# Optimization experiments

Measured on AMD Instinct MI355X. Metric: run time of the kernel, lower is better.

The kernel has to match this reference:

```python
"""Hybrid bidirectional encoder block (1 layer) with adaLN conditioning.

Per layer (pre-RMSNorm, adaLN shift/scale/gate from the per-sequence vector c):
  1. half-step SwiGLU FFN (macaron, residual weight 1/2)
  2. parallel head-group token mixing: ONE combined input projection whose columns
     are partitioned between
       A) short gated convolution group: y = B * conv3(C * x_in), centred depthwise conv
       B) bidirectional RWKV-7 time mixing group: forward + backward generalized
          delta-rule scans with data-dependent vector decay and in-context learning rate,
          separate decay / learning-rate parameters per direction, summed,
     outputs concatenated over head groups into ONE output projection
  3. half-step SwiGLU FFN (macaron, residual weight 1/2)
then a final adaLN-modulated RMSNorm.

Inputs: x (BATCH, SEQ, D_MODEL) float32, c (BATCH, D_MODEL) float32, plus weights.
Output: (BATCH, SEQ, D_MODEL).
"""
import jax, jax.numpy as jnp
from jax import lax

D_MODEL = 1024
BATCH = 4
SEQ = 8192
DEPTH = 1

D_MIX = D_MODEL
D_CONV = D_MIX // 2
CONV_WIDTH = 3
D_RWKV = D_MIX - D_CONV
RWKV_HEAD = 64
RWKV_HEADS = D_RWKV // RWKV_HEAD
DECAY_LORA = 64
AAA_LORA = 64
GATE_LORA = 128
N_DIR = 2
D_FF = 2816
N_LAYER_MOD = 9
RMS_EPS = 1e-6
GN_EPS = 64e-5
L2_EPS = 1e-12
MACARON = 0.5
RWKV_COLS = 3 * D_RWKV + DECAY_LORA + AAA_LORA + GATE_LORA
W_IN_COLS = 3 * D_CONV + RWKV_COLS


def rmsnorm(x, g):
    xf = x.astype(jnp.float32)
    y = xf * lax.rsqrt(jnp.mean(xf * xf, axis=-1, keepdims=True) + RMS_EPS)
    return (y * g.astype(jnp.float32)).astype(x.dtype)


def modulate(x, g, shift, scale):
    return rmsnorm(x, g) * (1.0 + scale[:, None, :]) + shift[:, None, :]


def swiglu(h, w_gate, w_up, w_down):
    a = jnp.einsum('btd,df->btf', h, w_gate)
    b = jnp.einsum('btd,df->btf', h, w_up)
    return jnp.einsum('btf,fd->btd', jax.nn.silu(a) * b, w_down)


def short_conv(u, conv_w, conv_b):
    C = u.shape[-1]
    rhs = conv_w.reshape(CONV_WIDTH, 1, C)
    pad = (CONV_WIDTH - 1) // 2
    y = lax.conv_general_dilated(u, rhs, window_strides=(1,), padding=((pad, pad),),
                                 dimension_numbers=('NWC', 'WIO', 'NWC'),
                                 feature_group_count=C)
    return y + conv_b


def centred_token_shift(u, mu):
    prev = jnp.pad(u, ((0, 0), (1, 0), (0, 0)))[:, :-1]
    nxt = jnp.pad(u, ((0, 0), (0, 1), (0, 0)))[:, 1:]
    return u + mu * (0.5 * (prev + nxt) - u)


def _heads(t):
    return t.reshape(t.shape[:-1] + (RWKV_HEADS, RWKV_HEAD))


def _dir_shared(t):
    s = jnp.stack([t, jnp.flip(t, axis=1)], axis=0)
    return jnp.moveaxis(s, 2, 0)


def _dir_own(t):
    s = jnp.stack([t[0], jnp.flip(t[1], axis=1)], axis=0)
    return jnp.moveaxis(s, 2, 0)


def _rwkv7_step(S, inp):
    r_t, w_t, k_t, v_t, kk_t, kka_t = inp
    sa = jnp.einsum('dbhvk,dbhk->dbhv', S, kk_t)
    S = (S * w_t[..., None, :] - sa[..., None] * kka_t[..., None, :]
         + v_t[..., None] * k_t[..., None, :])
    y = jnp.einsum('dbhvk,dbhk->dbhv', S, r_t)
    return S, y


def rwkv7_bidir(u, mu, w0, w_up, a0, a_up, g_up, k_k, k_a, r_k, gn_w, gn_b):
    f32 = jnp.float32
    Bsz, T, _ = u.shape
    u = centred_token_shift(u, mu)
    s1, s2, s3 = D_RWKV, 2 * D_RWKV, 3 * D_RWKV
    s4, s5 = s3 + DECAY_LORA, s3 + DECAY_LORA + AAA_LORA
    r, k, v, xw, xa, xg = jnp.split(u, [s1, s2, s3, s4, s5], axis=-1)
    r, k, v = r.astype(f32), k.astype(f32), v.astype(f32)
    z = w0.astype(f32)[:, None, None, :] + jnp.einsum(
        'btl,dlc->dbtc', jnp.tanh(xw), w_up).astype(f32)
    w = jnp.exp(-jnp.exp(-jax.nn.softplus(-z) - 0.5))
    a = jax.nn.sigmoid(a0.astype(f32)[:, None, None, :] + jnp.einsum(
        'btl,dlc->dbtc', xa, a_up).astype(f32))
    g = jnp.einsum('btl,lc->btc', jax.nn.sigmoid(xg), g_up).astype(f32)
    kk = _heads(k * k_k.astype(f32))
    kk = kk * lax.rsqrt(jnp.sum(kk * kk, axis=-1, keepdims=True) + L2_EPS)
    k_d = k[None] * (1.0 + (a - 1.0) * k_a.astype(f32))
    a_h, k_dh = _heads(a), _heads(k_d)
    r_h, v_h = _heads(r), _heads(v)
    xs = (_dir_shared(r_h), _dir_own(_heads(w)), _dir_own(k_dh), _dir_shared(v_h),
          _dir_shared(kk), _dir_own(kk[None] * a_h))
    S0 = jnp.zeros((N_DIR, Bsz, RWKV_HEADS, RWKV_HEAD, RWKV_HEAD), f32)
    _, ys = lax.scan(_rwkv7_step, S0, xs)
    ys = jnp.moveaxis(ys, 0, 2)
    y = ys[0] + jnp.flip(ys[1], axis=1)
    mean = jnp.mean(y, axis=-1, keepdims=True)
    var = jnp.mean(jnp.square(y - mean), axis=-1, keepdims=True)
    y = ((y - mean) * lax.rsqrt(var + GN_EPS)).reshape(Bsz, T, D_RWKV)
    y = y * gn_w.astype(f32) + gn_b.astype(f32)
    bonus = jnp.sum(r_h[None] * k_dh * _heads(r_k.astype(f32)), axis=(0, -1))[..., None] * v_h
    y = (y + bonus.reshape(Bsz, T, D_RWKV)) * g
    return y.astype(u.dtype)


def setup_inputs(seed: int = 0) -> dict:
    key = jax.random.key(seed)
    ks = iter(jax.random.split(key, 40))
    nrm = lambda shape, s: jax.random.normal(next(ks), shape, jnp.float32) * s
    L, D, F = DEPTH, D_MODEL, D_FF
    gain = lambda shape: 1.0 + nrm(shape, 0.02)
    return {
        "x": nrm((BATCH, SEQ, D), 1.0),
        "c": nrm((BATCH, D), 1.0),
        "ada_w": nrm((L, D, N_LAYER_MOD * D), 0.5 * D ** -0.5),
        "ada_b": nrm((L, N_LAYER_MOD * D), 0.02),
        "ffn1_norm": gain((L, D)),
        "ffn1_w_gate": nrm((L, D, F), D ** -0.5),
        "ffn1_w_up": nrm((L, D, F), D ** -0.5),
        "ffn1_w_down": nrm((L, F, D), F ** -0.5),
        "mix_norm": gain((L, D)),
        "w_in": nrm((L, D, W_IN_COLS), D ** -0.5),
        "conv_w": nrm((L, CONV_WIDTH, D_CONV), CONV_WIDTH ** -0.5),
        "conv_b": nrm((L, D_CONV), 0.02),
        "rwkv_mu": jax.random.uniform(next(ks), (L, RWKV_COLS), jnp.float32),
        "rwkv_w0": jax.random.uniform(next(ks), (L, N_DIR, D_RWKV), jnp.float32, -6.0, 1.0),
        "rwkv_w_up": nrm((L, N_DIR, DECAY_LORA, D_RWKV), 0.1 * DECAY_LORA ** -0.5),
        "rwkv_a0": nrm((L, N_DIR, D_RWKV), 0.1),
        "rwkv_a_up": nrm((L, N_DIR, AAA_LORA, D_RWKV), 0.1 * AAA_LORA ** -0.5),
        "rwkv_g_up": nrm((L, GATE_LORA, D_RWKV), GATE_LORA ** -0.5),
        "rwkv_k_k": 0.85 + nrm((L, D_RWKV), 0.02),
        "rwkv_k_a": 1.0 + nrm((L, D_RWKV), 0.02),
        "rwkv_r_k": nrm((L, D_RWKV), 0.1),
        "rwkv_gn_w": gain((L, D_RWKV)),
        "rwkv_gn_b": nrm((L, D_RWKV), 0.02),
        "w_out": nrm((L, D_MIX, D), D_MIX ** -0.5),
        "ffn2_norm": gain((L, D)),
        "ffn2_w_gate": nrm((L, D, F), D ** -0.5),
        "ffn2_w_up": nrm((L, D, F), D ** -0.5),
        "ffn2_w_down": nrm((L, F, D), F ** -0.5),
        "final_ada_w": nrm((D, 2 * D), 0.5 * D ** -0.5),
        "final_ada_b": nrm((2 * D,), 0.02),
        "final_norm": gain((D,)),
    }


def reference(x, c, ada_w, ada_b, ffn1_norm, ffn1_w_gate, ffn1_w_up, ffn1_w_down,
              mix_norm, w_in, conv_w, conv_b, rwkv_mu, rwkv_w0, rwkv_w_up, rwkv_a0,
              rwkv_a_up, rwkv_g_up, rwkv_k_k, rwkv_k_a, rwkv_r_k, rwkv_gn_w, rwkv_gn_b,
              w_out, ffn2_norm, ffn2_w_gate, ffn2_w_up, ffn2_w_down,
              final_ada_w, final_ada_b, final_norm):
    c_act = jax.nn.silu(c)
    for l in range(DEPTH):
        mod = jnp.einsum('bd,dm->bm', c_act, ada_w[l]) + ada_b[l]
        sh1, sc1, gt1, sh2, sc2, gt2, sh3, sc3, gt3 = jnp.split(mod, N_LAYER_MOD, axis=-1)
        h = modulate(x, ffn1_norm[l], sh1, sc1)
        x = x + MACARON * gt1[:, None, :] * swiglu(h, ffn1_w_gate[l], ffn1_w_up[l], ffn1_w_down[l])
        h = modulate(x, mix_norm[l], sh2, sc2)
        proj = jnp.einsum('btd,dk->btk', h, w_in[l])
        cb, cc, cx, ru = jnp.split(proj, [D_CONV, 2 * D_CONV, 3 * D_CONV], axis=-1)
        y_conv = cb * short_conv(cc * cx, conv_w[l], conv_b[l])
        y_rwkv = rwkv7_bidir(ru, rwkv_mu[l], rwkv_w0[l], rwkv_w_up[l], rwkv_a0[l],
                             rwkv_a_up[l], rwkv_g_up[l], rwkv_k_k[l], rwkv_k_a[l],
                             rwkv_r_k[l], rwkv_gn_w[l], rwkv_gn_b[l])
        y = jnp.einsum('btk,kd->btd', jnp.concatenate([y_conv, y_rwkv], axis=-1), w_out[l])
        x = x + gt2[:, None, :] * y
        h = modulate(x, ffn2_norm[l], sh3, sc3)
        x = x + MACARON * gt3[:, None, :] * swiglu(h, ffn2_w_gate[l], ffn2_w_up[l], ffn2_w_down[l])
    fmod = jnp.einsum('bd,dm->bm', c_act, final_ada_w) + final_ada_b
    fsh, fsc = jnp.split(fmod, 2, axis=-1)
    return modulate(x, final_norm, fsh, fsc)
```

## Files before the change

kernel.hip:

```cpp
#include <hip/hip_runtime.h>
#include <hip/hip_cooperative_groups.h>
#include <cstdio>
namespace cg = cooperative_groups;
namespace pg8 {
#define PG8_LAS __attribute__((address_space(3)))
typedef unsigned short bf16_t;
typedef short bf16x8 __attribute__((ext_vector_type(8)));
typedef float f32x4 __attribute__((ext_vector_type(4)));
typedef unsigned u32x4 __attribute__((ext_vector_type(4)));
constexpr int BM = 256, BK = 64, HALF = 128, HTB = HALF * BK * 2  , STAGE_BYTES = 8 * HTB, NXCD = 8, WGM = 8;

__host__ __device__ __forceinline__ int lds_byte(int r, int c) { const int st = (r >> 4) * 2 + (c >> 5), rr = r & 15, cc = c & 31, ob = rr * 64 + cc * 2; return st * 1024 + (ob ^ (((ob >> 9) & 1) << 5)); }
__host__ __device__ __forceinline__ void stage_rc(int b, int& R, int& C) { const int st = b / 1024, sb = b % 1024, swz = sb ^ (((sb >> 9) & 1) << 5); R = (st >> 1) * 16 + swz / 64; C = (st & 1) * 32 + (swz % 64) / 2; }
__host__ __device__ __forceinline__ int perm32(int rho) { const int n = rho >> 4, i = rho & 15; return 8 * (i >> 2) + 4 * n + (i & 3); }

struct Unit { int pm, pn; };
struct Gemm { const bf16_t* A; const bf16_t* Bt; int M, N, K; };

struct StaticOrder {
    int nM, nN, nwg, G, c;
    __host__ __device__ void init(int M, int N, int G_, int c_) { nM = M / BM; nN = N / BM; nwg = nM * nN; G = G_; c = c_; }
    __host__ __device__ bool next(int i, Unit& u) const {
        const long L = (long)i * G + c; if (L >= nwg) return false;
        int wgid = (int)L; { const int q = nwg / NXCD, r = nwg % NXCD, xcd = wgid % NXCD, off = wgid / NXCD; wgid = (xcd < r ? xcd * (q + 1) : r * (q + 1) + (xcd - r) * q) + off; }
// ... 316 lines not shown
            bf16_t* dst; int row;
            switch (job) {
                case 0: dst = (bf16_t*)(ws + WS_WGU1); row = 256 * (n >> 7) + (n & 127); break;
                case 1: dst = (bf16_t*)(ws + WS_WGU1); row = 256 * (n >> 7) + 128 + (n & 127); break;
                case 2: dst = (bf16_t*)(ws + WS_WD1); row = n; break;
                case 3: dst = (bf16_t*)(ws + WS_WGU2); row = 256 * (n >> 7) + (n & 127); break;
                case 4: dst = (bf16_t*)(ws + WS_WGU2); row = 256 * (n >> 7) + 128 + (n & 127); break;
                case 5: dst = (bf16_t*)(ws + WS_WD2); row = n; break;
                case 6: if (n < 1536) { dst = (bf16_t*)(ws + WS_WINC); row = n; } else { dst = (bf16_t*)(ws + WS_WINR); row = n - 1536; } break;
                default: dst = (bf16_t*)(ws + WS_WOUT); row = n; break;
            }
            float f[8];
#pragma unroll
            for (int q = 0; q < 8; ++q) f[q] = tile[(k8 + q) * 65 + nl];
            *(u32x4*)(dst + (size_t)row * K + kt * 64 + k8) = pack8_bf(f);
        }
        __syncthreads();
    }
    {
        bf16_t* WL = (bf16_t*)(ws + WS_WLORA);
        const float* w_up = p.in[14]; const float* a_up = p.in[16]; const float* g_up = p.in[17];
        for (int idx = blockIdx.x * NTHREADS + tid; idx < 2560 * 256; idx += gridDim.x * NTHREADS) {
            const int n = idx % 2560, k = idx / 2560;
            float val = 0.f;
            if (n < 1024) { const int d = n >> 9, c = n & 511; if (k < 64) val = w_up[(size_t)(d * 64 + k) * 512 + c]; }
            else if (n < 2048) { const int n2 = n - 1024, d = n2 >> 9, c = n2 & 511; if (k >= 64 && k < 128) val = a_up[(size_t)(d * 64 + k - 64) * 512 + c]; }
            else { const int c = n - 2048; if (k >= 128) val = g_up[(size_t)(k - 128) * 512 + c]; }
            WL[(size_t)n * 256 + k] = (bf16_t)(pk_bf16(val, val) & 0xffffu);
        }
    }
}

template <bool FINAL>
__device__ __forceinline__ void modulate_phase(const float* X, const float* gvec, const float* shift, const float* scale, int mod_ld, bf16_t* outH, float* outF, const int tid,
                                               const bf16_t* delta = nullptr, const float* dgate = nullptr) {
    const int lane = tid & 63, wid = tid >> 6;
    const int gw = blockIdx.x * 8 + wid, nw = gridDim.x * 8;
    f32x4 g4[4];
#pragma unroll
    for (int i = 0; i < 4; ++i) g4[i] = *(const f32x4*)(gvec + i * 256 + lane * 4);
    f32x4 x4[4], xn[4];
    if (gw < M_) {
#pragma unroll
        for (int i = 0; i < 4; ++i) x4[i] = *(const f32x4*)(X + (size_t)gw * 1024 + i * 256 + lane * 4);
    }
    for (int row = gw; row < M_; row += nw) {
        const int b = row >> 13;
        f32x4 sc4[4], sh4[4], gt[4]; u32x2 dw[4];
#pragma unroll
        for (int i = 0; i < 4; ++i) {
            sc4[i] = *(const f32x4*)(scale + (size_t)b * mod_ld + i * 256 + lane * 4);
            sh4[i] = *(const f32x4*)(shift + (size_t)b * mod_ld + i * 256 + lane * 4);
            if (FINAL) { dw[i] = *(const u32x2*)(delta + (size_t)row * 1024 + i * 256 + lane * 4); gt[i] = *(const f32x4*)(dgate + (size_t)b * 9216 + i * 256 + lane * 4); }
        }
        const int nrow = row + nw;
        if (nrow < M_) {
#pragma unroll
            for (int i = 0; i < 4; ++i) xn[i] = *(const f32x4*)(X + (size_t)nrow * 1024 + i * 256 + lane * 4);
        }
        float ss = 0.f;
#pragma unroll
        for (int i = 0; i < 4; ++i) {
            if (FINAL) x4[i] += (gt[i] * 0.5f) * (f32x4){bf_lo(dw[i].x), bf_hi(dw[i].x), bf_lo(dw[i].y), bf_hi(dw[i].y)};
            ss += x4[i][0] * x4[i][0] + x4[i][1] * x4[i][1] + x4[i][2] * x4[i][2] + x4[i][3] * x4[i][3];
        }
        ss = wave_sum64(ss);
        const float rstd = __builtin_amdgcn_rsqf(ss * (1.0f / 1024.0f) + 1e-6f);
#pragma unroll
        for (int i = 0; i < 4; ++i) {
            const f32x4 y = (x4[i] * rstd) * g4[i] * (sc4[i] + 1.0f) + sh4[i];
            if (FINAL) *(f32x4*)(outF + (size_t)row * 1024 + i * 256 + lane * 4) = y;
            else { u32x2 w; w.x = pk_bf16(y[0], y[1]); w.y = pk_bf16(y[2], y[3]); *(u32x2*)(outH + (size_t)row * 1024 + i * 256 + lane * 4) = w; }
        }
#pragma unroll
        for (int i = 0; i < 4; ++i) x4[i] = xn[i];
    }
}

__device__ __forceinline__ void prep_phase(const Params& p, const int tid) {
    const int lane = tid & 63, wid = tid >> 6;
    const int gw = blockIdx.x * 8 + wid, nw = gridDim.x * 8;
    unsigned char* ws = p.ws;
    const int c0 = lane * 8;
    {
        const bf16_t* PC = (const bf16_t*)(ws + WS_PROJC);
        bf16_t* YM = (bf16_t*)(ws + WS_YMIX);
        float cw0[8], cw1[8], cw2[8], cbv[8];
#pragma unroll
        for (int q = 0; q < 8; ++q) { cw0[q] = p.in[10][c0 + q]; cw1[q] = p.in[10][512 + c0 + q]; cw2[q] = p.in[10][1024 + c0 + q]; cbv[q] = p.in[11][c0 + q]; }
        for (int task = gw; task < M_ / 16; task += nw) {
            const int t0 = task * 16, tl0 = t0 & (T_ - 1);
            float up[8], uc[8], un[8], a[8], b[8];
            if (tl0 == 0) {
#pragma unroll
                for (int q = 0; q < 8; ++q) up[q] = 0.f;
            } else {
                load8_bf(PC + (size_t)(t0 - 1) * 1536 + 512 + c0, a); load8_bf(PC + (size_t)(t0 - 1) * 1536 + 1024 + c0, b);
#pragma unroll
                for (int q = 0; q < 8; ++q) up[q] = a[q] * b[q];
            }
            load8_bf(PC + (size_t)t0 * 1536 + 512 + c0, a); load8_bf(PC + (size_t)t0 * 1536 + 1024 + c0, b);
#pragma unroll
            for (int q = 0; q < 8; ++q) uc[q] = a[q] * b[q];
            for (int i = 0; i < 16; ++i) {
                const int tok = t0 + i;
                if (tl0 + i + 1 < T_) {
                    load8_bf(PC + (size_t)(tok + 1) * 1536 + 512 + c0, a); load8_bf(PC + (size_t)(tok + 1) * 1536 + 1024 + c0, b);
#pragma unroll
                    for (int q = 0; q < 8; ++q) un[q] = a[q] * b[q];
                } else {
#pragma unroll
                    for (int q = 0; q < 8; ++q) un[q] = 0.f;
                }
                float cbr[8], y[8];
                load8_bf(PC + (size_t)tok * 1536 + c0, cbr);
#pragma unroll
                for (int q = 0; q < 8; ++q) y[q] = cbr[q] * (cw0[q] * up[q] + cw1[q] * uc[q] + cw2[q] * un[q] + cbv[q]);
                *(u32x4*)(YM + (size_t)tok * 1024 + c0) = pack8_bf(y);
#pragma unroll
                for (int q = 0; q < 8; ++q) { up[q] = uc[q]; uc[q] = un[q]; }
            }
        }
    }
    {
        const bf16_t* PR = (const bf16_t*)(ws + WS_PROJR);
        bf16_t* Ro = (bf16_t*)(ws + WS_R); bf16_t* Ko = (bf16_t*)(ws + WS_K); bf16_t* Vo = (bf16_t*)(ws + WS_V); bf16_t* KKo = (bf16_t*)(ws + WS_KK); bf16_t* APo = (bf16_t*)(ws + WS_AP);
        const float* mu = p.in[12]; const float* k_k = p.in[18];
        float mur[8], muk[8], muv[8], mus[4], kkw[8];
#pragma unroll
        for (int q = 0; q < 8; ++q) { mur[q] = mu[c0 + q]; muk[q] = mu[512 + c0 + q]; muv[q] = mu[1024 + c0 + q]; kkw[q] = k_k[c0 + q]; }
#pragma unroll
        for (int q = 0; q < 4; ++q) mus[q] = mu[1536 + lane * 4 + q];
        for (int task = gw; task < M_ / 16; task += nw) {
            const int t0 = task * 16, tl0 = t0 & (T_ - 1);
            float pr[8], pk[8], pv[8], ps[4], cr[8], ck[8], cv[8], cs[4], nr[8], nk[8], nv[8], ns[4];
            if (tl0 == 0) {
#pragma unroll
                for (int q = 0; q < 8; ++q) { pr[q] = 0.f; pk[q] = 0.f; pv[q] = 0.f; }
#pragma unroll
                for (int q = 0; q < 4; ++q) ps[q] = 0.f;
            } else {
                const bf16_t* b = PR + (size_t)(t0 - 1) * 1792;
                load8_bf(b + c0, pr); load8_bf(b + 512 + c0, pk); load8_bf(b + 1024 + c0, pv);
                const u32x2 w = *(const u32x2*)(b + 1536 + lane * 4); ps[0] = bf_lo(w.x); ps[1] = bf_hi(w.x); ps[2] = bf_lo(w.y); ps[3] = bf_hi(w.y);
            }
            {
                const bf16_t* b = PR + (size_t)t0 * 1792;
                load8_bf(b + c0, cr); load8_bf(b + 512 + c0, ck); load8_bf(b + 1024 + c0, cv);
                const u32x2 w = *(const u32x2*)(b + 1536 + lane * 4); cs[0] = bf_lo(w.x); cs[1] = bf_hi(w.x); cs[2] = bf_lo(w.y); cs[3] = bf_hi(w.y);
            }
            for (int i = 0; i < 16; ++i) {
                const int tok = t0 + i;
                if (tl0 + i + 1 < T_) {
                    const bf16_t* b = PR + (size_t)(tok + 1) * 1792;
                    load8_bf(b + c0, nr); load8_bf(b + 512 + c0, nk); load8_bf(b + 1024 + c0, nv);
                    const u32x2 w = *(const u32x2*)(b + 1536 + lane * 4); ns[0] = bf_lo(w.x); ns[1] = bf_hi(w.x); ns[2] = bf_lo(w.y); ns[3] = bf_hi(w.y);
                } else {
#pragma unroll
                    for (int q = 0; q < 8; ++q) { nr[q] = 0.f; nk[q] = 0.f; nv[q] = 0.f; }
#pragma unroll
                    for (int q = 0; q < 4; ++q) ns[q] = 0.f;
                }
                float rs[8], ks[8], vs[8], kkv[8], ss = 0.f;
#pragma unroll
                for (int q = 0; q < 8; ++q) {
                    rs[q] = cr[q] + mur[q] * (0.5f * (pr[q] + nr[q]) - cr[q]);
                    ks[q] = ck[q] + muk[q] * (0.5f * (pk[q] + nk[q]) - ck[q]);
                    vs[q] = cv[q] + muv[q] * (0.5f * (pv[q] + nv[q]) - cv[q]);
                    kkv[q] = ks[q] * kkw[q]; ss += kkv[q] * kkv[q];
                }
                ss = sum8(ss);
                const float rn = __builtin_amdgcn_rsqf(ss + 1e-12f);
#pragma unroll
                for (int q = 0; q < 8; ++q) kkv[q] *= rn;
                *(u32x4*)(Ro + (size_t)tok * 512 + c0) = pack8_bf(rs);
                *(u32x4*)(Ko + (size_t)tok * 512 + c0) = pack8_bf(ks);
                *(u32x4*)(Vo + (size_t)tok * 512 + c0) = pack8_bf(vs);
                *(u32x4*)(KKo + (size_t)tok * 512 + c0) = pack8_bf(kkv);
                float sv[4];
#pragma unroll
                for (int q = 0; q < 4; ++q) {
                    const float s = cs[q] + mus[q] * (0.5f * (ps[q] + ns[q]) - cs[q]);
                    const float th = 2.0f * sigm(2.0f * s) - 1.0f, sg = sigm(s);
                    sv[q] = lane < 16 ? th : (lane < 32 ? s : sg);
                }
                { u32x2 w; w.x = pk_bf16(sv[0], sv[1]); w.y = pk_bf16(sv[2], sv[3]); *(u32x2*)(APo + (size_t)tok * 256 + lane * 4) = w; }
#pragma unroll
                for (int q = 0; q < 8; ++q) { pr[q] = cr[q]; pk[q] = ck[q]; pv[q] = cv[q]; cr[q] = nr[q]; ck[q] = nk[q]; cv[q] = nv[q]; }
#pragma unroll
                for (int q = 0; q < 4; ++q) { ps[q] = cs[q]; cs[q] = ns[q]; }
            }
        }
    }
}

typedef float f32x2 __attribute__((ext_vector_type(2)));
template <int CTRL> __device__ __forceinline__ float dpp_add(float x) { return x + __int_as_float(__builtin_amdgcn_update_dpp(0, __float_as_int(x), CTRL, 0xf, 0xf, false)); }
__device__ __forceinline__ float allsum16(float x) { x = dpp_add<0x121>(x); x = dpp_add<0x122>(x); x = dpp_add<0x124>(x); x = dpp_add<0x128>(x); return x; }
#define SCAN_BAR() asm volatile("s_waitcnt lgkmcnt(0)\n\ts_barrier" ::: "memory")
constexpr int SC_STEP = 1536, SC_CH = 32, SC_BUF = SC_STEP * SC_CH, SC_NCH = T_ / SC_CH;
struct ScanOps { f32x4 W, KK, KKA, KD, WR, VC; };
template <int S> __device__ __forceinline__ void scan_ld(ScanOps& o, const unsigned bp, const unsigned vp) {
    asm volatile("ds_read_b128 %0, %1 offset:%2" : "=v"(o.KK) : "v"(bp), "n"(S * SC_STEP + 256));
    asm volatile("ds_read_b128 %0, %1 offset:%2" : "=v"(o.WR) : "v"(bp), "n"(S * SC_STEP + 1024));
    asm volatile("ds_read_b128 %0, %1 offset:%2" : "=v"(o.VC) : "v"(vp), "n"(S * SC_STEP));
    asm volatile("ds_read_b128 %0, %1 offset:%2" : "=v"(o.W) : "v"(bp), "n"(S * SC_STEP));
    asm volatile("ds_read_b128 %0, %1 offset:%2" : "=v"(o.KD) : "v"(bp), "n"(S * SC_STEP + 768));
    asm volatile("ds_read_b128 %0, %1 offset:%2" : "=v"(o.KKA) : "v"(bp), "n"(S * SC_STEP + 512));
}
template <int N> __device__ __forceinline__ void scan_wait(ScanOps& o) {
    asm volatile("s_waitcnt lgkmcnt(%6)" : "+v"(o.W), "+v"(o.KK), "+v"(o.KKA), "+v"(o.KD), "+v"(o.WR), "+v"(o.VC) : "n"(N));
}
__device__ __forceinline__ float scan_step(f32x2& s01, f32x2& s23, const ScanOps& o) {
    const float v = o.VC[0];
    f32x2 pa = s01 * (f32x2){o.KK[0], o.KK[1]}; pa = s23 * (f32x2){o.KK[2], o.KK[3]} + pa;
    f32x2 pb = s01 * (f32x2){o.WR[0], o.WR[1]} + (f32x2){o.VC[2], o.VC[3]}; pb = s23 * (f32x2){o.WR[2], o.WR[3]} + pb;
    float sa = pa[0] + pa[1], pp = pb[0] + pb[1];
    f32x2 t01 = s01 * (f32x2){o.W[0], o.W[1]};
    sa = dpp_add<0x121>(sa); pp = dpp_add<0x121>(pp);
    f32x2 t23 = s23 * (f32x2){o.W[2], o.W[3]};
    sa = dpp_add<0x122>(sa); pp = dpp_add<0x122>(pp);
    t01 = (f32x2){o.KD[0], o.KD[1]} * (f32x2){v, v} + t01;
    sa = dpp_add<0x124>(sa); pp = dpp_add<0x124>(pp);
    t23 = (f32x2){o.KD[2], o.KD[3]} * (f32x2){v, v} + t23;
    sa = dpp_add<0x128>(sa); pp = dpp_add<0x128>(pp);
    const f32x2 nsa = {-sa, -sa};
    s01 = (f32x2){o.KKA[0], o.KKA[1]} * nsa + t01; s23 = (f32x2){o.KKA[2], o.KKA[3]} * nsa + t23;
    return __builtin_fmaf(-sa, o.VC[1], pp);
}
template <int S> __device__ __forceinline__ void scan_pair(f32x2& s01, f32x2& s23, float& ybuf, ScanOps& A, ScanOps& B, const unsigned bp, const unsigned vp, const int j,
                                                          bf16_t* const yrow, const long ystep) {
    scan_ld<S + 1>(B, bp, vp);
    scan_wait<6>(A);
    const float y0 = scan_step(s01, s23, A);
    ybuf = (j == (S & 15)) ? y0 : ybuf;
    if constexpr (S + 2 < SC_CH) { scan_ld<S + 2>(A, bp, vp); scan_wait<6>(B); } else { scan_wait<0>(B); }
    const float y1 = scan_step(s01, s23, B);
    ybuf = (j == ((S + 1) & 15)) ? y1 : ybuf;
    if constexpr (((S + 2) & 15) == 0) yrow[(long)((S + 2) / 16 - 1) * 16 * ystep] = (bf16_t)(pk_bf16(ybuf, ybuf) & 0xffffu);
    if constexpr (S + 2 < SC_CH) scan_pair<S + 2>(s01, s23, ybuf, A, B, bp, vp, j, yrow, ystep);
}

__device__ __forceinline__ void scan_phase(const Params& p, LAS unsigned char* lds, const int tid) {
    const int lane = tid & 63, wid = __builtin_amdgcn_readfirstlane(tid >> 6);
    unsigned char* ws = p.ws;
    const bf16_t* Rg = (const bf16_t*)(ws + WS_R); const bf16_t* Kg = (const bf16_t*)(ws + WS_K); const bf16_t* Vg = (const bf16_t*)(ws + WS_V); const bf16_t* KKg = (const bf16_t*)(ws + WS_KK);
    for (int unit = blockIdx.x; unit < 256; unit += gridDim.x) {
        const int xcd = unit & 7, jj = unit >> 3, seq = xcd * 8 + (jj >> 2), rg = jj & 3;
        const int dir = seq >> 5, b = (seq >> 3) & 3, h = seq & 7;
        const size_t tokbase = (size_t)b * T_; const int ch0 = h * 64;
        const bf16_t* DWg = (const bf16_t*)(ws + WS_OUT5 + (size_t)dir * SZ_TOK512);
        const bf16_t* AAg = (const bf16_t*)(ws + WS_OUT5 + (size_t)(2 + dir) * SZ_TOK512);
        bf16_t* YSg = (bf16_t*)(ws + (dir ? WS_YS1 : WS_YS0));
        if (wid >= 4) {
            const int pt = tid - 256, sl = pt >> 4, kq = pt & 15;
            const f32x4 ka4 = *(const f32x4*)(p.in[19] + ch0 + 4 * kq);
            u32x2 rr[2], kr[2], kkr[2], ar[2], dr[2]; unsigned short vr[2];
#define SC_LOAD(c) do { _Pragma("unroll") for (int e = 0; e < 2; ++e) { const int s = (c) * SC_CH + sl + 16 * e; const int t = dir ? (T_ - 1 - s) : s; \
                const size_t o = (tokbase + t) * 512 + ch0 + 4 * kq; \
                rr[e] = *(const u32x2*)(Rg + o); kr[e] = *(const u32x2*)(Kg + o); kkr[e] = *(const u32x2*)(KKg + o); ar[e] = *(const u32x2*)(AAg + o); dr[e] = *(const u32x2*)(DWg + o); \
                vr[e] = Vg[(tokbase + t) * 512 + ch0 + rg * 16 + kq]; } } while (0)
#define SC_CONV(bufi) do { _Pragma("unroll") for (int e = 0; e < 2; ++e) { LAS unsigned char* bp = lds + (bufi) * SC_BUF + (sl + 16 * e) * SC_STEP; \
                const f32x4 r4 = {bf_lo(rr[e].x), bf_hi(rr[e].x), bf_lo(rr[e].y), bf_hi(rr[e].y)}; \
                const f32x4 k4 = {bf_lo(kr[e].x), bf_hi(kr[e].x), bf_lo(kr[e].y), bf_hi(kr[e].y)}; \
                const f32x4 q4 = {bf_lo(kkr[e].x), bf_hi(kkr[e].x), bf_lo(kkr[e].y), bf_hi(kkr[e].y)}; \
                const f32x4 a4 = {h_lo(ar[e].x), h_hi(ar[e].x), h_lo(ar[e].y), h_hi(ar[e].y)}; \
                f32x4 w4; w4[0] = __builtin_amdgcn_exp2f(-h_lo(dr[e].x)); w4[1] = __builtin_amdgcn_exp2f(-h_hi(dr[e].x)); w4[2] = __builtin_amdgcn_exp2f(-h_lo(dr[e].y)); w4[3] = __builtin_amdgcn_exp2f(-h_hi(dr[e].y)); \
                const f32x4 kka4 = q4 * a4, kd4 = k4 * ((a4 - 1.0f) * ka4 + 1.0f), wr4 = w4 * r4; \
                const f32x4 c1v = kka4 * r4, c2v = kd4 * r4; \
                float c1 = (c1v[0] + c1v[1]) + (c1v[2] + c1v[3]), c2 = (c2v[0] + c2v[1]) + (c2v[2] + c2v[3]); \
                c1 = allsum16(c1); c2 = allsum16(c2); \
                const float vv = __uint_as_float((unsigned)vr[e] << 16); \
                *(LAS f32x4*)(bp + 16 * kq) = w4; *(LAS f32x4*)(bp + 256 + 16 * kq) = q4; *(LAS f32x4*)(bp + 512 + 16 * kq) = kka4; *(LAS f32x4*)(bp + 768 + 16 * kq) = kd4; *(LAS f32x4*)(bp + 1024 + 16 * kq) = wr4; \
                *(LAS f32x4*)(bp + 1280 + 16 * kq) = (f32x4){vv, c1, vv * c2 * 0.0625f, 0.f}; } } while (0)
            SC_LOAD(0); SC_CONV(0); SC_LOAD(1);
            SCAN_BAR();
            for (int c = 0; c < SC_NCH; ++c) {
                if (c + 1 < SC_NCH) { SC_CONV((c + 1) & 1); }
                if (c + 2 < SC_NCH) { SC_LOAD(c + 2); }
                SCAN_BAR();
            }
#undef SC_LOAD
#undef SC_CONV
        } else {
            const int j = lane & 15, rr_ = lane >> 4, row = rg * 16 + wid * 4 + rr_;
            f32x2 s01 = {0.f, 0.f}, s23 = {0.f, 0.f};
            float ybuf = 0.f;
            const unsigned lbase = (unsigned)(size_t)lds;
            const long ystep = dir ? -512 : 512;
            SCAN_BAR();
            for (int c = 0; c < SC_NCH; ++c) {
                const unsigned cb = lbase + (c & 1) * SC_BUF;
                const unsigned bp = cb + 16 * j, vp = cb + 1280 + 16 * (wid * 4 + rr_);
                const int sg = c * SC_CH + j; const int t = dir ? (T_ - 1 - sg) : sg;
                bf16_t* const yrow = YSg + (tokbase + t) * 512 + ch0 + row;
                ScanOps A, B;
                scan_ld<0>(A, bp, vp);
                scan_pair<0>(s01, s23, ybuf, A, B, bp, vp, j, yrow, ystep);
                SCAN_BAR();
            }
        }
    }
}

__device__ __forceinline__ void combine_phase(const Params& p, const int tid) {
    const int lane = tid & 63, wid = tid >> 6;
    const int gw = blockIdx.x * 8 + wid, nw = gridDim.x * 8;
    unsigned char* ws = p.ws;
    const int c0 = lane * 8;
    const bf16_t* Y0 = (const bf16_t*)(ws + WS_YS0); const bf16_t* Y1 = (const bf16_t*)(ws + WS_YS1);
    const bf16_t* Rg = (const bf16_t*)(ws + WS_R); const bf16_t* Kg = (const bf16_t*)(ws + WS_K); const bf16_t* Vg = (const bf16_t*)(ws + WS_V);
    const bf16_t* A0 = (const bf16_t*)(ws + WS_OUT5 + 2 * SZ_TOK512); const bf16_t* A1 = (const bf16_t*)(ws + WS_OUT5 + 3 * SZ_TOK512); const bf16_t* Gg = (const bf16_t*)(ws + WS_OUT5 + 4 * SZ_TOK512);
    bf16_t* YM = (bf16_t*)(ws + WS_YMIX);
    float gnw[8], gnb[8], rk[8], ka[8];
#pragma unroll
    for (int q = 0; q < 8; ++q) { gnw[q] = p.in[21][c0 + q]; gnb[q] = p.in[22][c0 + q]; rk[q] = p.in[20][c0 + q]; ka[q] = p.in[19][c0 + q]; }
    u32x4 cur[8], nxt[8];
#define CMB_LOAD(dst, tk) do { const size_t o_ = (size_t)(tk) * 512 + c0; dst[0] = *(const u32x4*)(Y0 + o_); dst[1] = *(const u32x4*)(Y1 + o_); dst[2] = *(const u32x4*)(Rg + o_); dst[3] = *(const u32x4*)(Kg + o_); \
        dst[4] = *(const u32x4*)(Vg + o_); dst[5] = *(const u32x4*)(Gg + o_); dst[6] = *(const u32x4*)(A0 + o_); dst[7] = *(const u32x4*)(A1 + o_); } while (0)
    if (gw < M_) CMB_LOAD(cur, gw);
    for (int tok = gw; tok < M_; tok += nw) {
        if (tok + nw < M_) CMB_LOAD(nxt, tok + nw);
        float y0[8], y1[8], r[8], k[8], v[8], a0[8], a1[8], g[8];
        unpack8_bf(cur[0], y0); unpack8_bf(cur[1], y1); unpack8_bf(cur[2], r); unpack8_bf(cur[3], k); unpack8_bf(cur[4], v); unpack8_bf(cur[5], g);
        unpack8_h(cur[6], a0); unpack8_h(cur[7], a1);
        float y[8], s = 0.f, bs = 0.f;
#pragma unroll
        for (int q = 0; q < 8; ++q) { y[q] = y0[q] + y1[q]; s += y[q]; bs += r[q] * k[q] * rk[q] * (2.0f + (a0[q] + a1[q] - 2.0f) * ka[q]); }
        s = sum8(s); bs = sum8(bs);
        const float mean = s * (1.0f / 64.0f);
        float qv = 0.f;
#pragma unroll
        for (int q = 0; q < 8; ++q) { y[q] -= mean; qv += y[q] * y[q]; }
        qv = sum8(qv);
        const float rstd = __builtin_amdgcn_rsqf(qv * (1.0f / 64.0f) + 64e-5f);
        float o8[8];
#pragma unroll
        for (int q = 0; q < 8; ++q) o8[q] = ((y[q] * rstd) * gnw[q] + gnb[q] + bs * v[q]) * g[q];
        *(u32x4*)(YM + (size_t)tok * 1024 + 512 + c0) = pack8_bf(o8);
#pragma unroll
        for (int q = 0; q < 8; ++q) cur[q] = nxt[q];
    }
#undef CMB_LOAD
}

#define XB_TMO      128
#define XB_XCNT(j)  (256  + 64 * (j))
#define XB_XSUB(j)  (1280 + 64 * (j))
#define XB_XGEN(j)  (2304 + 64 * (j))
#define XB_TOP      3328
#define XB_TOPGEN   3392
#define XCD_BAR_WORDS 3456
#define XB_SPIN_CAP (1u << 18)

__device__ __forceinline__ unsigned xb_ld(unsigned* p)              { return __hip_atomic_load(p, __ATOMIC_RELAXED, __HIP_MEMORY_SCOPE_AGENT); }
__device__ __forceinline__ unsigned xb_add(unsigned* p, unsigned v) { return __hip_atomic_fetch_add(p, v, __ATOMIC_RELAXED, __HIP_MEMORY_SCOPE_AGENT); }
__device__ __forceinline__ unsigned xb_xcc_id() { return (unsigned)__builtin_amdgcn_s_getreg((3 << 11) | 20) & 0xFu; }
#define XB_SPIN(cond, bar) do { unsigned _sp = 0; while (cond) { __builtin_amdgcn_s_sleep(1); \
    if ((++_sp & 255u) == 0u) { if (xb_ld(&(bar)[XB_TMO])) break; if (_sp > XB_SPIN_CAP) { atomicAdd(&(bar)[XB_TMO], 1u); break; } } } } while (0)

struct XcdBarrier {
    unsigned* bar; unsigned x;
    volatile LAS unsigned* st;
};

__device__ __forceinline__ XcdBarrier xcd_barrier_post(unsigned* bar, volatile LAS unsigned* st) {
    XcdBarrier b; b.bar = bar; b.x = xb_xcc_id(); b.st = st;
    if (threadIdx.x == 0) (void)xb_add(&bar[XB_XCNT(b.x)], 1u);
    return b;
}
__device__ __forceinline__ void xcd_barrier_complete(unsigned* bar, unsigned x, unsigned& nloc, unsigned& nx) {
    const unsigned G = gridDim.x * gridDim.y * gridDim.z;
    unsigned sum, cnt, mine, sp = 0u;
    for (;;) {
        sum = 0u; cnt = 0u; mine = 0u;
#pragma unroll
        for (unsigned j = 0; j < 16; ++j) { const unsigned c = xb_ld(&bar[XB_XCNT(j)]); sum += c; cnt += (c > 0u) ? 1u : 0u; mine = (j == x) ? c : mine; }
        if (sum == G) break;
        __builtin_amdgcn_s_sleep(1);
        if ((++sp & 255u) == 0u) { if (xb_ld(&bar[XB_TMO])) break; if (sp > XB_SPIN_CAP) { atomicAdd(&bar[XB_TMO], 1u); break; } }
    }
// ... 122 lines not shown
```

Before: 2.472 ms.

## Pack scan operands to fp16 in LDS, double scan chunk, prefetch prep loads

```diff
diff --git a/kernel.hip b/kernel.hip
--- a/kernel.hip
+++ b/kernel.hip
@@ -422,6 +422,7 @@
     const int gw = blockIdx.x * 8 + wid, nw = gridDim.x * 8;
     unsigned char* ws = p.ws;
     const int c0 = lane * 8;
+    const u32x4 z4 = {0u, 0u, 0u, 0u};
     {
         const bf16_t* PC = (const bf16_t*)(ws + WS_PROJC);
         bf16_t* YM = (bf16_t*)(ws + WS_YMIX);
@@ -431,6 +432,7 @@
         for (int task = gw; task < M_ / 16; task += nw) {
             const int t0 = task * 16, tl0 = t0 & (T_ - 1);
             float up[8], uc[8], un[8], a[8], b[8];
+            u32x4 n1c, n1x, n2c, n2x, cb1, cb2;
             if (tl0 == 0) {
 #pragma unroll
                 for (int q = 0; q < 8; ++q) up[q] = 0.f;
@@ -442,23 +444,23 @@
             load8_bf(PC + (size_t)t0 * 1536 + 512 + c0, a); load8_bf(PC + (size_t)t0 * 1536 + 1024 + c0, b);
 #pragma unroll
             for (int q = 0; q < 8; ++q) uc[q] = a[q] * b[q];
+            cb1 = *(const u32x4*)(PC + (size_t)t0 * 1536 + c0);
+            if (tl0 + 1 < T_) { n1c = *(const u32x4*)(PC + (size_t)(t0 + 1) * 1536 + 512 + c0); n1x = *(const u32x4*)(PC + (size_t)(t0 + 1) * 1536 + 1024 + c0); } else { n1c = z4; n1x = z4; }
             for (int i = 0; i < 16; ++i) {
                 const int tok = t0 + i;
-                if (tl0 + i + 1 < T_) {
-                    load8_bf(PC + (size_t)(tok + 1) * 1536 + 512 + c0, a); load8_bf(PC + (size_t)(tok + 1) * 1536 + 1024 + c0, b);
-#pragma unroll
-                    for (int q = 0; q < 8; ++q) un[q] = a[q] * b[q];
-                } else {
-#pragma unroll
-                    for (int q = 0; q < 8; ++q) un[q] = 0.f;
-                }
+                if (tl0 + i + 2 < T_ && i < 15) { n2c = *(const u32x4*)(PC + (size_t)(tok + 2) * 1536 + 512 + c0); n2x = *(const u32x4*)(PC + (size_t)(tok + 2) * 1536 + 1024 + c0); } else { n2c = z4; n2x = z4; }
+                if (i < 15) cb2 = *(const u32x4*)(PC + (size_t)(tok + 1) * 1536 + c0); else cb2 = z4;
+                unpack8_bf(n1c, a); unpack8_bf(n1x, b);
+#pragma unroll
+                for (int q = 0; q < 8; ++q) un[q] = a[q] * b[q];
                 float cbr[8], y[8];
-                load8_bf(PC + (size_t)tok * 1536 + c0, cbr);
+                unpack8_bf(cb1, cbr);
 #pragma unroll
                 for (int q = 0; q < 8; ++q) y[q] = cbr[q] * (cw0[q] * up[q] + cw1[q] * uc[q] + cw2[q] * un[q] + cbv[q]);
                 *(u32x4*)(YM + (size_t)tok * 1024 + c0) = pack8_bf(y);
 #pragma unroll
                 for (int q = 0; q < 8; ++q) { up[q] = uc[q]; uc[q] = un[q]; }
+                n1c = n2c; n1x = n2x; cb1 = cb2;
             }
         }
     }
@@ -471,36 +473,24 @@
         for (int q = 0; q < 8; ++q) { mur[q] = mu[c0 + q]; muk[q] = mu[512 + c0 + q]; muv[q] = mu[1024 + c0 + q]; kkw[q] = k_k[c0 + q]; }
 #pragma unroll
         for (int q = 0; q < 4; ++q) mus[q] = mu[1536 + lane * 4 + q];
+#define PR_LOAD(R_, K_, V_, S_, tk) do { const bf16_t* b_ = PR + (size_t)(tk) * 1792; R_ = *(const u32x4*)(b_ + c0); K_ = *(const u32x4*)(b_ + 512 + c0); V_ = *(const u32x4*)(b_ + 1024 + c0); S_ = *(const u32x2*)(b_ + 1536 + lane * 4); } while (0)
+#define PR_ZERO(R_, K_, V_, S_) do { R_ = z4; K_ = z4; V_ = z4; S_ = (u32x2){0u, 0u}; } while (0)
         for (int task = gw; task < M_ / 16; task += nw) {
             const int t0 = task * 16, tl0 = t0 & (T_ - 1);
             float pr[8], pk[8], pv[8], ps[4], cr[8], ck[8], cv[8], cs[4], nr[8], nk[8], nv[8], ns[4];
-            if (tl0 == 0) {
-#pragma unroll
-                for (int q = 0; q < 8; ++q) { pr[q] = 0.f; pk[q] = 0.f; pv[q] = 0.f; }
-#pragma unroll
-                for (int q = 0; q < 4; ++q) ps[q] = 0.f;
-            } else {
-                const bf16_t* b = PR + (size_t)(t0 - 1) * 1792;
-                load8_bf(b + c0, pr); load8_bf(b + 512 + c0, pk); load8_bf(b + 1024 + c0, pv);
-                const u32x2 w = *(const u32x2*)(b + 1536 + lane * 4); ps[0] = bf_lo(w.x); ps[1] = bf_hi(w.x); ps[2] = bf_lo(w.y); ps[3] = bf_hi(w.y);
+            u32x4 r1, k1, v1, r2, k2, v2; u32x2 s1, s2;
+            {
+                u32x4 r0, k0, v0; u32x2 s0;
+                if (tl0 == 0) PR_ZERO(r0, k0, v0, s0); else PR_LOAD(r0, k0, v0, s0, t0 - 1);
+                unpack8_bf(r0, pr); unpack8_bf(k0, pk); unpack8_bf(v0, pv); ps[0] = bf_lo(s0.x); ps[1] = bf_hi(s0.x); ps[2] = bf_lo(s0.y); ps[3] = bf_hi(s0.y);
+                PR_LOAD(r0, k0, v0, s0, t0);
+                unpack8_bf(r0, cr); unpack8_bf(k0, ck); unpack8_bf(v0, cv); cs[0] = bf_lo(s0.x); cs[1] = bf_hi(s0.x); cs[2] = bf_lo(s0.y); cs[3] = bf_hi(s0.y);
             }
-            {
-                const bf16_t* b = PR + (size_t)t0 * 1792;
-                load8_bf(b + c0, cr); load8_bf(b + 512 + c0, ck); load8_bf(b + 1024 + c0, cv);
-                const u32x2 w = *(const u32x2*)(b + 1536 + lane * 4); cs[0] = bf_lo(w.x); cs[1] = bf_hi(w.x); cs[2] = bf_lo(w.y); cs[3] = bf_hi(w.y);
-            }
+            if (tl0 + 1 < T_) PR_LOAD(r1, k1, v1, s1, t0 + 1); else PR_ZERO(r1, k1, v1, s1);
             for (int i = 0; i < 16; ++i) {
                 const int tok = t0 + i;
-                if (tl0 + i + 1 < T_) {
-                    const bf16_t* b = PR + (size_t)(tok + 1) * 1792;
-                    load8_bf(b + c0, nr); load8_bf(b + 512 + c0, nk); load8_bf(b + 1024 + c0, nv);
-                    const u32x2 w = *(const u32x2*)(b + 1536 + lane * 4); ns[0] = bf_lo(w.x); ns[1] = bf_hi(w.x); ns[2] = bf_lo(w.y); ns[3] = bf_hi(w.y);
-                } else {
-#pragma unroll
-                    for (int q = 0; q < 8; ++q) { nr[q] = 0.f; nk[q] = 0.f; nv[q] = 0.f; }
-#pragma unroll
-                    for (int q = 0; q < 4; ++q) ns[q] = 0.f;
-                }
+                if (tl0 + i + 2 < T_ && i < 15) PR_LOAD(r2, k2, v2, s2, tok + 2); else PR_ZERO(r2, k2, v2, s2);
+                unpack8_bf(r1, nr); unpack8_bf(k1, nk); unpack8_bf(v1, nv); ns[0] = bf_lo(s1.x); ns[1] = bf_hi(s1.x); ns[2] = bf_lo(s1.y); ns[3] = bf_hi(s1.y);
                 float rs[8], ks[8], vs[8], kkv[8], ss = 0.f;
 #pragma unroll
                 for (int q = 0; q < 8; ++q) {
@@ -529,8 +519,11 @@
                 for (int q = 0; q < 8; ++q) { pr[q] = cr[q]; pk[q] = ck[q]; pv[q] = cv[q]; cr[q] = nr[q]; ck[q] = nk[q]; cv[q] = nv[q]; }
 #pragma unroll
                 for (int q = 0; q < 4; ++q) { ps[q] = cs[q]; cs[q] = ns[q]; }
+                r1 = r2; k1 = k2; v1 = v2; s1 = s2;
             }
         }
+#undef PR_LOAD
+#undef PR_ZERO
     }
 }
 
@@ -538,47 +531,47 @@
 template <int CTRL> __device__ __forceinline__ float dpp_add(float x) { return x + __int_as_float(__builtin_amdgcn_update_dpp(0, __float_as_int(x), CTRL, 0xf, 0xf, false)); }
 __device__ __forceinline__ float allsum16(float x) { x = dpp_add<0x121>(x); x = dpp_add<0x122>(x); x = dpp_add<0x124>(x); x = dpp_add<0x128>(x); return x; }
 #define SCAN_BAR() asm volatile("s_waitcnt lgkmcnt(0)\n\ts_barrier" ::: "memory")
-constexpr int SC_STEP = 1536, SC_CH = 32, SC_BUF = SC_STEP * SC_CH, SC_NCH = T_ / SC_CH;
-struct ScanOps { f32x4 W, KK, KKA, KD, WR, VC; };
+constexpr int SC_STEP = 1024, SC_CH = 64, SC_BUF = SC_STEP * SC_CH, SC_NCH = T_ / SC_CH;
+typedef _Float16 h8 __attribute__((ext_vector_type(8)));
+struct ScanOps { f32x4 W; u32x4 KKWR, KKAKD; f32x4 VC; };
 template <int S> __device__ __forceinline__ void scan_ld(ScanOps& o, const unsigned bp, const unsigned vp) {
-    asm volatile("ds_read_b128 %0, %1 offset:%2" : "=v"(o.KK) : "v"(bp), "n"(S * SC_STEP + 256));
-    asm volatile("ds_read_b128 %0, %1 offset:%2" : "=v"(o.WR) : "v"(bp), "n"(S * SC_STEP + 1024));
+    asm volatile("ds_read_b128 %0, %1 offset:%2" : "=v"(o.KKWR) : "v"(bp), "n"(S * SC_STEP + 256));
     asm volatile("ds_read_b128 %0, %1 offset:%2" : "=v"(o.VC) : "v"(vp), "n"(S * SC_STEP));
     asm volatile("ds_read_b128 %0, %1 offset:%2" : "=v"(o.W) : "v"(bp), "n"(S * SC_STEP));
-    asm volatile("ds_read_b128 %0, %1 offset:%2" : "=v"(o.KD) : "v"(bp), "n"(S * SC_STEP + 768));
-    asm volatile("ds_read_b128 %0, %1 offset:%2" : "=v"(o.KKA) : "v"(bp), "n"(S * SC_STEP + 512));
+    asm volatile("ds_read_b128 %0, %1 offset:%2" : "=v"(o.KKAKD) : "v"(bp), "n"(S * SC_STEP + 512));
 }
 template <int N> __device__ __forceinline__ void scan_wait(ScanOps& o) {
-    asm volatile("s_waitcnt lgkmcnt(%6)" : "+v"(o.W), "+v"(o.KK), "+v"(o.KKA), "+v"(o.KD), "+v"(o.WR), "+v"(o.VC) : "n"(N));
-}
-__device__ __forceinline__ float scan_step(f32x2& s01, f32x2& s23, const ScanOps& o) {
+    asm volatile("s_waitcnt lgkmcnt(%4)" : "+v"(o.W), "+v"(o.KKWR), "+v"(o.KKAKD), "+v"(o.VC) : "n"(N));
+}
+__device__ __forceinline__ float scan_step(float (&st)[4], const ScanOps& o) {
+    const h8 a = __builtin_bit_cast(h8, o.KKWR), b = __builtin_bit_cast(h8, o.KKAKD);
     const float v = o.VC[0];
-    f32x2 pa = s01 * (f32x2){o.KK[0], o.KK[1]}; pa = s23 * (f32x2){o.KK[2], o.KK[3]} + pa;
-    f32x2 pb = s01 * (f32x2){o.WR[0], o.WR[1]} + (f32x2){o.VC[2], o.VC[3]}; pb = s23 * (f32x2){o.WR[2], o.WR[3]} + pb;
-    float sa = pa[0] + pa[1], pp = pb[0] + pb[1];
-    f32x2 t01 = s01 * (f32x2){o.W[0], o.W[1]};
+    float pa = __builtin_fmaf(st[0], (float)a[0], o.VC[3]); pa = __builtin_fmaf(st[1], (float)a[1], pa); pa = __builtin_fmaf(st[2], (float)a[2], pa);
+    float pb = __builtin_fmaf(st[0], (float)a[4], o.VC[1]); pb = __builtin_fmaf(st[1], (float)a[5], pb); pb = __builtin_fmaf(st[2], (float)a[6], pb);
+    float sa = __builtin_fmaf(st[3], (float)a[3], pa);
+    float pp = __builtin_fmaf(st[3], (float)a[7], pb);
+    const float m0 = st[0] * o.W[0], m1 = st[1] * o.W[1];
     sa = dpp_add<0x121>(sa); pp = dpp_add<0x121>(pp);
-    f32x2 t23 = s23 * (f32x2){o.W[2], o.W[3]};
+    const float m2 = st[2] * o.W[2], m3 = st[3] * o.W[3];
     sa = dpp_add<0x122>(sa); pp = dpp_add<0x122>(pp);
-    t01 = (f32x2){o.KD[0], o.KD[1]} * (f32x2){v, v} + t01;
+    const float t0 = __builtin_fmaf((float)b[4], v, m0), t1 = __builtin_fmaf((float)b[5], v, m1);
     sa = dpp_add<0x124>(sa); pp = dpp_add<0x124>(pp);
-    t23 = (f32x2){o.KD[2], o.KD[3]} * (f32x2){v, v} + t23;
+    const float t2 = __builtin_fmaf((float)b[6], v, m2), t3 = __builtin_fmaf((float)b[7], v, m3);
     sa = dpp_add<0x128>(sa); pp = dpp_add<0x128>(pp);
-    const f32x2 nsa = {-sa, -sa};
-    s01 = (f32x2){o.KKA[0], o.KKA[1]} * nsa + t01; s23 = (f32x2){o.KKA[2], o.KKA[3]} * nsa + t23;
-    return __builtin_fmaf(-sa, o.VC[1], pp);
-}
-template <int S> __device__ __forceinline__ void scan_pair(f32x2& s01, f32x2& s23, float& ybuf, ScanOps& A, ScanOps& B, const unsigned bp, const unsigned vp, const int j,
+    st[0] = __builtin_fmaf(-(float)b[0], sa, t0); st[1] = __builtin_fmaf(-(float)b[1], sa, t1); st[2] = __builtin_fmaf(-(float)b[2], sa, t2); st[3] = __builtin_fmaf(-(float)b[3], sa, t3);
+    return __builtin_fmaf(-sa, o.VC[2], pp);
+}
+template <int S> __device__ __forceinline__ void scan_pair(float (&st)[4], float& ybuf, ScanOps& A, ScanOps& B, const unsigned bp, const unsigned vp, const int j,
                                                           bf16_t* const yrow, const long ystep) {
     scan_ld<S + 1>(B, bp, vp);
-    scan_wait<6>(A);
-    const float y0 = scan_step(s01, s23, A);
+    scan_wait<4>(A);
+    const float y0 = scan_step(st, A);
     ybuf = (j == (S & 15)) ? y0 : ybuf;
-    if constexpr (S + 2 < SC_CH) { scan_ld<S + 2>(A, bp, vp); scan_wait<6>(B); } else { scan_wait<0>(B); }
-    const float y1 = scan_step(s01, s23, B);
+    if constexpr (S + 2 < SC_CH) { scan_ld<S + 2>(A, bp, vp); scan_wait<4>(B); } else { scan_wait<0>(B); }
+    const float y1 = scan_step(st, B);
     ybuf = (j == ((S + 1) & 15)) ? y1 : ybuf;
     if constexpr (((S + 2) & 15) == 0) yrow[(long)((S + 2) / 16 - 1) * 16 * ystep] = (bf16_t)(pk_bf16(ybuf, ybuf) & 0xffffu);
-    if constexpr (S + 2 < SC_CH) scan_pair<S + 2>(s01, s23, ybuf, A, B, bp, vp, j, yrow, ystep);
+    if constexpr (S + 2 < SC_CH) scan_pair<S + 2>(st, ybuf, A, B, bp, vp, j, yrow, ystep);
 }
 
 __device__ __forceinline__ void scan_phase(const Params& p, LAS unsigned char* lds, const int tid) {
@@ -594,25 +587,29 @@
         bf16_t* YSg = (bf16_t*)(ws + (dir ? WS_YS1 : WS_YS0));
         if (wid >= 4) {
             const int pt = tid - 256, sl = pt >> 4, kq = pt & 15;
-            const f32x4 ka4 = *(const f32x4*)(p.in[19] + ch0 + 4 * kq);
-            u32x2 rr[2], kr[2], kkr[2], ar[2], dr[2]; unsigned short vr[2];
-#define SC_LOAD(c) do { _Pragma("unroll") for (int e = 0; e < 2; ++e) { const int s = (c) * SC_CH + sl + 16 * e; const int t = dir ? (T_ - 1 - s) : s; \
+            float ka4[4];
+#pragma unroll
+            for (int q = 0; q < 4; ++q) ka4[q] = p.in[19][ch0 + 4 * kq + q];
+            u32x2 rr[4], kr[4], kkr[4], ar[4], dr[4]; unsigned short vr[4];
+#define SC_LOAD(c) do { _Pragma("unroll") for (int e = 0; e < 4; ++e) { const int s = (c) * SC_CH + sl + 16 * e; const int t = dir ? (T_ - 1 - s) : s; \
                 const size_t o = (tokbase + t) * 512 + ch0 + 4 * kq; \
                 rr[e] = *(const u32x2*)(Rg + o); kr[e] = *(const u32x2*)(Kg + o); kkr[e] = *(const u32x2*)(KKg + o); ar[e] = *(const u32x2*)(AAg + o); dr[e] = *(const u32x2*)(DWg + o); \
                 vr[e] = Vg[(tokbase + t) * 512 + ch0 + rg * 16 + kq]; } } while (0)
-#define SC_CONV(bufi) do { _Pragma("unroll") for (int e = 0; e < 2; ++e) { LAS unsigned char* bp = lds + (bufi) * SC_BUF + (sl + 16 * e) * SC_STEP; \
-                const f32x4 r4 = {bf_lo(rr[e].x), bf_hi(rr[e].x), bf_lo(rr[e].y), bf_hi(rr[e].y)}; \
-                const f32x4 k4 = {bf_lo(kr[e].x), bf_hi(kr[e].x), bf_lo(kr[e].y), bf_hi(kr[e].y)}; \
-                const f32x4 q4 = {bf_lo(kkr[e].x), bf_hi(kkr[e].x), bf_lo(kkr[e].y), bf_hi(kkr[e].y)}; \
-                const f32x4 a4 = {h_lo(ar[e].x), h_hi(ar[e].x), h_lo(ar[e].y), h_hi(ar[e].y)}; \
-                f32x4 w4; w4[0] = __builtin_amdgcn_exp2f(-h_lo(dr[e].x)); w4[1] = __builtin_amdgcn_exp2f(-h_hi(dr[e].x)); w4[2] = __builtin_amdgcn_exp2f(-h_lo(dr[e].y)); w4[3] = __builtin_amdgcn_exp2f(-h_hi(dr[e].y)); \
-                const f32x4 kka4 = q4 * a4, kd4 = k4 * ((a4 - 1.0f) * ka4 + 1.0f), wr4 = w4 * r4; \
-                const f32x4 c1v = kka4 * r4, c2v = kd4 * r4; \
-                float c1 = (c1v[0] + c1v[1]) + (c1v[2] + c1v[3]), c2 = (c2v[0] + c2v[1]) + (c2v[2] + c2v[3]); \
+#define SC_CONV(bufi) do { _Pragma("unroll") for (int e = 0; e < 4; ++e) { LAS unsigned char* bp = lds + (bufi) * SC_BUF + (sl + 16 * e) * SC_STEP; \
+                const float r_[4] = {bf_lo(rr[e].x), bf_hi(rr[e].x), bf_lo(rr[e].y), bf_hi(rr[e].y)}; \
+                const float k_[4] = {bf_lo(kr[e].x), bf_hi(kr[e].x), bf_lo(kr[e].y), bf_hi(kr[e].y)}; \
+                const float q_[4] = {bf_lo(kkr[e].x), bf_hi(kkr[e].x), bf_lo(kkr[e].y), bf_hi(kkr[e].y)}; \
+                const float a_[4] = {h_lo(ar[e].x), h_hi(ar[e].x), h_lo(ar[e].y), h_hi(ar[e].y)}; \
+                const float d_[4] = {h_lo(dr[e].x), h_hi(dr[e].x), h_lo(dr[e].y), h_hi(dr[e].y)}; \
+                f32x4 w4; float kka4[4], kd4[4], wr4[4]; float c1 = 0.f, c2 = 0.f; \
+                _Pragma("unroll") for (int q = 0; q < 4; ++q) { w4[q] = __builtin_amdgcn_exp2f(-d_[q]); kka4[q] = q_[q] * a_[q]; kd4[q] = k_[q] * (1.0f + (a_[q] - 1.0f) * ka4[q]); wr4[q] = w4[q] * r_[q]; \
+                    c1 += kka4[q] * r_[q]; c2 += kd4[q] * r_[q]; } \
                 c1 = allsum16(c1); c2 = allsum16(c2); \
                 const float vv = __uint_as_float((unsigned)vr[e] << 16); \
-                *(LAS f32x4*)(bp + 16 * kq) = w4; *(LAS f32x4*)(bp + 256 + 16 * kq) = q4; *(LAS f32x4*)(bp + 512 + 16 * kq) = kka4; *(LAS f32x4*)(bp + 768 + 16 * kq) = kd4; *(LAS f32x4*)(bp + 1024 + 16 * kq) = wr4; \
-                *(LAS f32x4*)(bp + 1280 + 16 * kq) = (f32x4){vv, c1, vv * c2 * 0.0625f, 0.f}; } } while (0)
+                u32x4 kkwr, kkakd; kkwr.x = pk_f16(q_[0], q_[1]); kkwr.y = pk_f16(q_[2], q_[3]); kkwr.z = pk_f16(wr4[0], wr4[1]); kkwr.w = pk_f16(wr4[2], wr4[3]); \
+                kkakd.x = pk_f16(kka4[0], kka4[1]); kkakd.y = pk_f16(kka4[2], kka4[3]); kkakd.z = pk_f16(kd4[0], kd4[1]); kkakd.w = pk_f16(kd4[2], kd4[3]); \
+                *(LAS f32x4*)(bp + 16 * kq) = w4; *(LAS u32x4*)(bp + 256 + 16 * kq) = kkwr; *(LAS u32x4*)(bp + 512 + 16 * kq) = kkakd; \
+                *(LAS f32x4*)(bp + 768 + 16 * kq) = (f32x4){vv, vv * c2 * 0.0625f, c1, 0.f}; } } while (0)
             SC_LOAD(0); SC_CONV(0); SC_LOAD(1);
             SCAN_BAR();
             for (int c = 0; c < SC_NCH; ++c) {
@@ -624,19 +621,20 @@
 #undef SC_CONV
         } else {
             const int j = lane & 15, rr_ = lane >> 4, row = rg * 16 + wid * 4 + rr_;
-            f32x2 s01 = {0.f, 0.f}, s23 = {0.f, 0.f};
+            float st[4] = {0.f, 0.f, 0.f, 0.f};
             float ybuf = 0.f;
             const unsigned lbase = (unsigned)(size_t)lds;
             const long ystep = dir ? -512 : 512;
             SCAN_BAR();
             for (int c = 0; c < SC_NCH; ++c) {
                 const unsigned cb = lbase + (c & 1) * SC_BUF;
-                const unsigned bp = cb + 16 * j, vp = cb + 1280 + 16 * (wid * 4 + rr_);
+                const unsigned bp = cb + 16 * j, vp = cb + 768 + 16 * (wid * 4 + rr_);
                 const int sg = c * SC_CH + j; const int t = dir ? (T_ - 1 - sg) : sg;
                 bf16_t* const yrow = YSg + (tokbase + t) * 512 + ch0 + row;
                 ScanOps A, B;
                 scan_ld<0>(A, bp, vp);
-                scan_pair<0>(s01, s23, ybuf, A, B, bp, vp, j, yrow, ystep);
+                scan_pair<0>(st, ybuf, A, B, bp, vp, j, yrow, ystep);
+                asm volatile("" : "+v"(st[0]), "+v"(st[1]), "+v"(st[2]), "+v"(st[3]));
                 SCAN_BAR();
             }
         }
```

After: 2.465 ms. No clear change (-0.3%).
